# Kernel tuning notes

Hardware: AMD Instinct MI355X
Metric: run time of the kernel (lower is better)

## Reference

```python
"""Hybrid chunk-causal streaming encoder: one inference step for two request groups that share weights.

Layer pattern (DEPTH = 4): even layers run mixers A (chunked gMLP spatial gating, 8 heads) and
B (multi-scale trailing pooling, 4 channel groups) as parallel head groups behind one combined
input projection and one output projection. Odd layers run C (Conformer convolution module) and
D (short gated width-3 convolution) the same way. Every layer is followed by a squared-ReLU MLP.
Pre-RMSNorm before each sub-layer, plain residual adds, final RMSNorm.

Inputs:
  x_prompt      (BATCH, SEQ, D_MODEL)          first SEQ frames of BATCH new streams (positions 0..SEQ-1)
  x_sample      (DEC_BATCH, DEC_SEQ, D_MODEL)  next frames of running streams (positions PAST_LEN..)
  state_pool    (N_EVEN, DEC_BATCH, 15, B_WIDTH)  last 15 pooling-input rows per even layer
  state_conv_c  (N_ODD, DEC_BATCH, 30, C_WIDTH)   last 30 GLU-output rows (width-31 conv) per odd layer
  state_conv_d  (N_ODD, DEC_BATCH, 2, D_WIDTH)    last 2 gated rows (width-3 conv) per odd layer
  followed by all weights.

Output tuple:
  y_prompt        (BATCH, SEQ, D_MODEL)
  y_sample        (DEC_BATCH, DEC_SEQ, D_MODEL)
  new_pool_p      (N_EVEN, BATCH, 15, B_WIDTH)
  new_conv_c_p    (N_ODD, BATCH, 30, C_WIDTH)
  new_conv_d_p    (N_ODD, BATCH, 2, D_WIDTH)
  new_a_v_s       (N_EVEN, DEC_BATCH, DEC_SEQ, A_WIDTH)  normalised v rows of the new 128-block
  new_pool_s      (N_EVEN, DEC_BATCH, 15, B_WIDTH)
  new_conv_c_s    (N_ODD, DEC_BATCH, 30, C_WIDTH)
  new_conv_d_s    (N_ODD, DEC_BATCH, 2, D_WIDTH)
"""
import jax, jax.numpy as jnp
from jax import lax

D_MODEL = 1024
BATCH = 2
SEQ = 8192
DEPTH = 4
DEC_BATCH = 32
DEC_SEQ = 64
PAST_LEN = 4096

CHUNK = 64
N_EVEN = DEPTH - DEPTH // 2
N_ODD = DEPTH // 2
A_HEADS = 8
A_HEAD_DIM = D_MODEL // 16
A_WIDTH = A_HEADS * A_HEAD_DIM
A_BLOCK = 128
POOL_WINDOWS = (2, 4, 8, 16)
B_GROUPS = len(POOL_WINDOWS)
B_GROUP_DIM = D_MODEL // 8
B_WIDTH = B_GROUPS * B_GROUP_DIM
POOL_HIST = max(POOL_WINDOWS) - 1
C_WIDTH = D_MODEL // 2
C_KERNEL = 31
D_WIDTH = D_MODEL // 2
D_KERNEL = 3
EVEN_IN = 2 * A_WIDTH + B_WIDTH
ODD_IN = 2 * C_WIDTH + 3 * D_WIDTH
MIX_WIDTH = A_WIDTH + B_WIDTH
D_FF = 4 * D_MODEL
EPS = 1e-6


def rms_norm(x, g):
    xf = x.astype(jnp.float32)
    y = xf * lax.rsqrt(jnp.mean(xf * xf, axis=-1, keepdims=True) + EPS)
    return (y * g.astype(jnp.float32)).astype(x.dtype)


def layer_norm(x, g, b):
    xf = x.astype(jnp.float32)
    mu = jnp.mean(xf, axis=-1, keepdims=True)
    xc = xf - mu
    y = xc * lax.rsqrt(jnp.mean(xc * xc, axis=-1, keepdims=True) + EPS)
    return (y * g.astype(jnp.float32) + b.astype(jnp.float32)).astype(x.dtype)


def causal_dwconv(x_ext, w):
    c = w.shape[1]
    return lax.conv_general_dilated(
        x_ext, w[:, None, :].astype(x_ext.dtype), window_strides=(1,), padding="VALID",
        dimension_numbers=("NWC", "WIO", "NWC"), feature_group_count=c)


def chunk_gating(u, v, w_s, b_s):
    n, t = v.shape[0], v.shape[1]
    nb = -(-t // A_BLOCK)
    pad = nb * A_BLOCK - t
    vp = jnp.pad(v, ((0, 0), (0, pad), (0, 0), (0, 0))).reshape(n, nb, A_BLOCK, A_HEADS, A_HEAD_DIM)
    cidx = jnp.arange(A_BLOCK) // CHUNK
    mask = (cidx[None, :] <= cidx[:, None]).astype(w_s.dtype)
    mixed = jnp.einsum("hij,nbjhc->nbihc", w_s * mask[None], vp)
    mixed = mixed + b_s.T[None, None, :, :, None]
    mixed = mixed.reshape(n, nb * A_BLOCK, A_HEADS, A_HEAD_DIM)[:, :t]
    return u * mixed


def multiscale_pool(xb_ext, pos0):
    n, te, _ = xb_ext.shape
    t = te - POOL_HIST
    xf = xb_ext.astype(jnp.float32)
    csum = jnp.concatenate([jnp.zeros((n, 1, B_WIDTH), jnp.float32), jnp.cumsum(xf, axis=1)], axis=1)
    pos = pos0 + jnp.arange(t)
    outs = []
    for g, w in enumerate(POOL_WINDOWS):
        cg = csum[..., g * B_GROUP_DIM:(g + 1) * B_GROUP_DIM]
        end = cg[:, POOL_HIST + 1:POOL_HIST + 1 + t]
        start = cg[:, POOL_HIST + 1 - w:POOL_HIST + 1 - w + t]
        cnt = jnp.minimum(w, pos + 1).astype(jnp.float32)[None, :, None]
        outs.append((end - start) / cnt)
    return jnp.concatenate(outs, axis=-1) - xf[:, POOL_HIST:]


def even_mixer(h, pos0, hist_pool, w_in, w_out, a_w_s, a_b_s, a_ln_g, a_ln_b, b_pool_w, b_scale):
    n, t, _ = h.shape
    z = h @ w_in
    a = jax.nn.gelu(z[..., :2 * A_WIDTH])
    u = a[..., :A_WIDTH]
    v = layer_norm(a[..., A_WIDTH:], a_ln_g, a_ln_b)
    ya = chunk_gating(u.reshape(n, t, A_HEADS, A_HEAD_DIM), v.reshape(n, t, A_HEADS, A_HEAD_DIM),
                      a_w_s, a_b_s).reshape(n, t, A_WIDTH)
    xb_ext = jnp.concatenate([hist_pool.astype(z.dtype), z[..., 2 * A_WIDTH:]], axis=1)
    pooled = multiscale_pool(xb_ext, pos0).astype(h.dtype).reshape(n, t, B_GROUPS, B_GROUP_DIM)
    yb = jnp.einsum("ntgc,gcd->ntgd", pooled, b_pool_w).reshape(n, t, B_WIDTH) * b_scale
    y = jnp.concatenate([ya, yb], axis=-1) @ w_out
    return y, v, xb_ext[:, -POOL_HIST:]


def odd_mixer(h, hist_c, hist_d, w_in, w_out, c_conv_w, c_conv_b, c_ln_g, c_ln_b, d_conv_w):
    z = h @ w_in
    c_in = z[..., :C_WIDTH] * jax.nn.sigmoid(z[..., C_WIDTH:2 * C_WIDTH])
    c_ext = jnp.concatenate([hist_c.astype(z.dtype), c_in], axis=1)
    c = causal_dwconv(c_ext, c_conv_w) + c_conv_b
    c = jax.nn.silu(layer_norm(c, c_ln_g, c_ln_b))
    o = 2 * C_WIDTH
    gate_b = z[..., o:o + D_WIDTH]
    gate_c = z[..., o + D_WIDTH:o + 2 * D_WIDTH]
    xt = z[..., o + 2 * D_WIDTH:]
    d_ext = jnp.concatenate([hist_d.astype(z.dtype), gate_c * xt], axis=1)
    d = gate_b * causal_dwconv(d_ext, d_conv_w)
    y = jnp.concatenate([c, d], axis=-1) @ w_out
    return y, c_ext[:, -(C_KERNEL - 1):], d_ext[:, -(D_KERNEL - 1):]


def trunk(x, pos0, hist_pool, hist_c, hist_d, norm_mix_g, norm_ffn_g, final_norm_g,
          w_in_even, w_out_even, a_w_s, a_b_s, a_ln_g, a_ln_b, b_pool_w, b_scale,
          w_in_odd, w_out_odd, c_conv_w, c_conv_b, c_ln_g, c_ln_b, d_conv_w, w_ff1, w_ff2):
    vs, pools, cs, ds = [], [], [], []
    for layer in range(DEPTH):
        i = layer // 2
        h = rms_norm(x, norm_mix_g[layer])
        if layer % 2 == 0:
            y, v_rows, pool_rows = even_mixer(h, pos0, hist_pool[i], w_in_even[i], w_out_even[i],
                                              a_w_s[i], a_b_s[i], a_ln_g[i], a_ln_b[i],
                                              b_pool_w[i], b_scale[i])
            vs.append(v_rows)
            pools.append(pool_rows)
        else:
            y, c_rows, d_rows = odd_mixer(h, hist_c[i], hist_d[i], w_in_odd[i], w_out_odd[i],
                                          c_conv_w[i], c_conv_b[i], c_ln_g[i], c_ln_b[i], d_conv_w[i])
            cs.append(c_rows)
            ds.append(d_rows)
        x = x + y
        h = rms_norm(x, norm_ffn_g[layer])
        x = x + jnp.square(jax.nn.relu(h @ w_ff1[layer])) @ w_ff2[layer]
    return rms_norm(x, final_norm_g), jnp.stack(vs), jnp.stack(pools), jnp.stack(cs), jnp.stack(ds)


def setup_inputs(seed: int = 0) -> dict:
    key = jax.random.key(seed)
    ks = jax.random.split(key, 32)
    f32 = jnp.float32

    def nrm(k, shape, scale):
        return jax.random.normal(k, shape, f32) * scale

    return {
        "x_prompt": nrm(ks[0], (BATCH, SEQ, D_MODEL), 1.0),
        "x_sample": nrm(ks[1], (DEC_BATCH, DEC_SEQ, D_MODEL), 1.0),
        "state_pool": nrm(ks[2], (N_EVEN, DEC_BATCH, POOL_HIST, B_WIDTH), 1.0),
        "state_conv_c": nrm(ks[3], (N_ODD, DEC_BATCH, C_KERNEL - 1, C_WIDTH), 0.5),
        "state_conv_d": nrm(ks[4], (N_ODD, DEC_BATCH, D_KERNEL - 1, D_WIDTH), 1.0),
        "norm_mix_g": 1.0 + nrm(ks[5], (DEPTH, D_MODEL), 0.05),
        "norm_ffn_g": 1.0 + nrm(ks[6], (DEPTH, D_MODEL), 0.05),
        "final_norm_g": 1.0 + nrm(ks[7], (D_MODEL,), 0.05),
        "w_in_even": nrm(ks[8], (N_EVEN, D_MODEL, EVEN_IN), D_MODEL ** -0.5),
        "w_out_even": nrm(ks[9], (N_EVEN, MIX_WIDTH, D_MODEL), 0.5 * MIX_WIDTH ** -0.5),
        "a_w_s": nrm(ks[10], (N_EVEN, A_HEADS, A_BLOCK, A_BLOCK), A_BLOCK ** -0.5),
        "a_b_s": 1.0 + nrm(ks[11], (N_EVEN, A_HEADS, A_BLOCK), 0.05),
        "a_ln_g": 1.0 + nrm(ks[12], (N_EVEN, A_WIDTH), 0.05),
        "a_ln_b": nrm(ks[13], (N_EVEN, A_WIDTH), 0.02),
        "b_pool_w": nrm(ks[14], (N_EVEN, B_GROUPS, B_GROUP_DIM, B_GROUP_DIM), B_GROUP_DIM ** -0.5),
        "b_scale": 1.0 + nrm(ks[15], (N_EVEN, B_WIDTH), 0.1),
        "w_in_odd": nrm(ks[16], (N_ODD, D_MODEL, ODD_IN), D_MODEL ** -0.5),
        "w_out_odd": nrm(ks[17], (N_ODD, MIX_WIDTH, D_MODEL), 0.5 * MIX_WIDTH ** -0.5),
        "c_conv_w": nrm(ks[18], (N_ODD, C_KERNEL, C_WIDTH), C_KERNEL ** -0.5),
        "c_conv_b": nrm(ks[19], (N_ODD, C_WIDTH), 0.02),
        "c_ln_g": 1.0 + nrm(ks[20], (N_ODD, C_WIDTH), 0.05),
        "c_ln_b": nrm(ks[21], (N_ODD, C_WIDTH), 0.02),
        "d_conv_w": nrm(ks[22], (N_ODD, D_KERNEL, D_WIDTH), D_KERNEL ** -0.5),
        "w_ff1": nrm(ks[23], (DEPTH, D_MODEL, D_FF), D_MODEL ** -0.5),
        "w_ff2": nrm(ks[24], (DEPTH, D_FF, D_MODEL), 0.5 * D_FF ** -0.5),
    }


def reference(x_prompt, x_sample, state_pool, state_conv_c, state_conv_d,
              norm_mix_g, norm_ffn_g, final_norm_g,
              w_in_even, w_out_even, a_w_s, a_b_s, a_ln_g, a_ln_b, b_pool_w, b_scale,
              w_in_odd, w_out_odd, c_conv_w, c_conv_b, c_ln_g, c_ln_b, d_conv_w, w_ff1, w_ff2):
    nb = x_prompt.shape[0]
    dt = x_prompt.dtype
    zero_pool = jnp.zeros((N_EVEN, nb, POOL_HIST, B_WIDTH), dt)
    zero_c = jnp.zeros((N_ODD, nb, C_KERNEL - 1, C_WIDTH), dt)
    zero_d = jnp.zeros((N_ODD, nb, D_KERNEL - 1, D_WIDTH), dt)
    y_prompt, _, new_pool_p, new_conv_c_p, new_conv_d_p = trunk(
        x_prompt, 0, zero_pool, zero_c, zero_d, norm_mix_g, norm_ffn_g, final_norm_g,
        w_in_even, w_out_even, a_w_s, a_b_s, a_ln_g, a_ln_b, b_pool_w, b_scale,
        w_in_odd, w_out_odd, c_conv_w, c_conv_b, c_ln_g, c_ln_b, d_conv_w, w_ff1, w_ff2)
    y_sample, new_a_v_s, new_pool_s, new_conv_c_s, new_conv_d_s = trunk(
        x_sample, PAST_LEN, state_pool, state_conv_c, state_conv_d, norm_mix_g, norm_ffn_g, final_norm_g,
        w_in_even, w_out_even, a_w_s, a_b_s, a_ln_g, a_ln_b, b_pool_w, b_scale,
        w_in_odd, w_out_odd, c_conv_w, c_conv_b, c_ln_g, c_ln_b, d_conv_w, w_ff1, w_ff2)
    return (y_prompt, y_sample, new_pool_p, new_conv_c_p, new_conv_d_p,
            new_a_v_s, new_pool_s, new_conv_c_s, new_conv_d_s)
```

## Files before the change

### kernel.hip

```cpp
#include <hip/hip_runtime.h>
#include <hip/hip_cooperative_groups.h>
#include <cstdio>
#include <cstdint>
#ifndef PROBE_SYNC2
#define PROBE_SYNC2 0
#define PROBE_MIX2 0
#define PROBE_CVT2 0
#define PROBE_FF1X2 0
#define PROBE_IN2 0
#define PROBE_OUT2 0
#define PROBE_FF2X2 0
#endif
namespace pg8 {
#define PG8_LAS __attribute__((address_space(3)))
typedef unsigned short bf16_t;
typedef short bf16x8 __attribute__((ext_vector_type(8)));
typedef float f32x4 __attribute__((ext_vector_type(4)));
typedef unsigned u32x4 __attribute__((ext_vector_type(4)));
constexpr int BM = 256, BK = 64, HALF = 128, HTB = HALF * BK * 2  , STAGE_BYTES = 8 * HTB, NXCD = 8, WGM = 8;

__host__ __device__ __forceinline__ int lds_byte(int r, int c) { const int st = (r >> 4) * 2 + (c >> 5), rr = r & 15, cc = c & 31, ob = rr * 64 + cc * 2; return st * 1024 + (ob ^ (((ob >> 9) & 1) << 5)); }
__host__ __device__ __forceinline__ void stage_rc(int b, int& R, int& C) { const int st = b / 1024, sb = b % 1024, swz = sb ^ (((sb >> 9) & 1) << 5); R = (st >> 1) * 16 + swz / 64; C = (st & 1) * 32 + (swz % 64) / 2; }
__host__ __device__ __forceinline__ int perm32(int rho) { const int n = rho >> 4, i = rho & 15; return 8 * (i >> 2) + 4 * n + (i & 3); }

struct Unit { int pm, pn, kt0, nkt, split; };
struct Gemm { const bf16_t* A; const bf16_t* Bt; int M, N, K; };

template <int NN> struct StaticOrderT {
    static constexpr int nM = 72, nN = NN, nwg = nM * nN, nkt_unused = 0;
    int G, c, nkt;
    __host__ __device__ void init(int K, int G_, int c_) { G = G_; c = c_; nkt = K / BK; }
    __host__ __device__ static void tile_of(int L, Unit& u) {
        static_assert(nwg % NXCD == 0 && nM % WGM == 0, "order constants");
        const int q = nwg / NXCD, xcd = L % NXCD, off = L / NXCD, wgid = xcd * q + off;
        const int nig = WGM * nN, gid = wgid / nig, fm = gid * WGM;
        u.pm = fm + ((wgid % nig) % WGM); u.pn = (wgid % nig) / WGM; }
    __host__ __device__ bool next(int i, Unit& u) const {
        const int L = i * G + c; if (L >= nwg) return false;
        tile_of(L, u); u.kt0 = 0; u.nkt = nkt; u.split = -1; return true;
    }
    __device__ __forceinline__ void a_ready(const Unit&) const {}
    __device__ __forceinline__ void done(const Unit&) const {}
};
constexpr int NS = 4;
struct TailOrder256 : StaticOrderT<4> {
    __host__ __device__ bool next(int i, Unit& u) const {
        const bool has_tail = c < 32 * NS, tail_now = has_tail && i == 0, full_now = has_tail ? (i == 1) : (i == 0);
        if (!(tail_now || full_now)) return false;
        tile_of(tail_now ? 256 + c / NS : c, u);
        u.nkt = tail_now ? nkt / NS : nkt; u.split = tail_now ? c % NS : -1; u.kt0 = tail_now ? (c % NS) * (nkt / NS) : 0;
        return true;
    }
};
__device__ __forceinline__ unsigned cvt_pk_bf16(float lo, float hi) { unsigned r; asm volatile("v_cvt_pk_bf16_f32 %0, %1, %2" : "=v"(r) : "v"(lo), "v"(hi)); return r; }
typedef float f32x2 __attribute__((ext_vector_type(2)));
constexpr float NORM_EPS = 1e-6f;
constexpr size_t EPI_WS_XB = (size_t)26 << 20, EPI_WS_SS = (size_t)206 << 20, EPI_WS_PART = (size_t)218 << 20, EPI_WS_CNT = (size_t)250 << 20;
typedef float f32x2e __attribute__((ext_vector_type(2)));
__device__ __forceinline__ float gelu_tanh(float v) {
    const float z = v * (1.0f + 0.044715f * v * v) * (-1.5957691216f * 1.4426950409f);
    return v * __builtin_amdgcn_rcpf(1.0f + __builtin_amdgcn_exp2f(z));
}
__device__ __forceinline__ float sigm(float g) { return __builtin_amdgcn_rcpf(1.0f + __builtin_amdgcn_exp2f(g * -1.4426950409f)); }
__device__ __forceinline__ float row_rstd(const float* ss, int row, int fq) {
    const f32x4 sp = *(const f32x4*)(ss + (size_t)row * 16 + fq * 4); float sr = (sp[0] + sp[1]) + (sp[2] + sp[3]); sr += __shfl_xor(sr, 16); sr += __shfl_xor(sr, 32);
    return __builtin_amdgcn_rsqf(sr * (1.0f / 1024.0f) + NORM_EPS);
}
__device__ __forceinline__ void row_rstd8(const float* ss, int row0, int fq, float (&rs)[2][4]) {
    f32x4 sp[2][4];
#pragma unroll
    for (int ai = 0; ai < 2; ++ai)
#pragma unroll
        for (int m = 0; m < 4; ++m) sp[ai][m] = *(const f32x4*)(ss + (size_t)(row0 + ai * HALF + m * 16) * 16 + fq * 4);
    asm volatile("" ::: "memory");
#pragma unroll
    for (int ai = 0; ai < 2; ++ai)
#pragma unroll
        for (int m = 0; m < 4; ++m) { float sr = (sp[ai][m][0] + sp[ai][m][1]) + (sp[ai][m][2] + sp[ai][m][3]); sr += __shfl_xor(sr, 16); sr += __shfl_xor(sr, 32);
            rs[ai][m] = __builtin_amdgcn_rsqf(sr * (1.0f / 1024.0f) + NORM_EPS); }
}
template <int MODE> struct EpiAct {
    static constexpr bool PERM = true, AFTER_DRAIN = false;
    bf16_t* O; int ldc; const float* ss; float* vst;
    __device__ __forceinline__ void operator()(f32x4 (&acc)[2][2][4][2], const Unit& u, int wr, int wc, int fr_, int fq_, int wid, int lane_) const {
// ... 265 lines not shown
#undef PG8_BAR
#undef PG8_SCHED
}
}

namespace cg = cooperative_groups;
#define GAS __attribute__((address_space(1)))
#define LAS __attribute__((address_space(3)))
typedef unsigned short bf16;
typedef unsigned v4u __attribute__((ext_vector_type(4)));
typedef unsigned v2u __attribute__((ext_vector_type(2)));
typedef float f32x4 __attribute__((ext_vector_type(4)));
typedef float f32x2 __attribute__((ext_vector_type(2)));
typedef short bf16x8 __attribute__((ext_vector_type(8)));

constexpr int NWAVES = 8, NTHR = 512;
constexpr int D = 1024, MP = 16384, MS = 2048, M = MP + MS, FF = 4096, EVEN_IN = 1536, ODD_IN = 2560, SEQ = 8192;
constexpr float EPS = 1e-6f;
constexpr int LDS_BYTES = 147456;
constexpr size_t MiB = 1u << 20;
constexpr size_t WS_SS = 206 * MiB;
constexpr size_t WS_WIN = 1 * MiB;
constexpr size_t WS_WOUT = 6 * MiB;
constexpr size_t WS_WFF1 = 10 * MiB;
constexpr size_t WS_WFF2 = 18 * MiB;
constexpr size_t WS_XB = 26 * MiB;
constexpr size_t WS_H = 62 * MiB;
constexpr size_t WS_Z = WS_H;
constexpr size_t WS_MIX = 152 * MiB;
constexpr size_t WS_PART = 218 * MiB;
constexpr size_t WS_CNT = 250 * MiB;
constexpr size_t CNT_BYTES = 8 * 256 * 4;
constexpr size_t WS_BAR = WS_CNT + CNT_BYTES;
constexpr size_t ZERO_BYTES = 24576;
constexpr size_t WS_VST = 251 * MiB;
constexpr size_t WS_END = 253 * MiB;
static_assert(pg8::NS == 4, "partial buffer sized for 4 slices");
static_assert(pg8::EPI_WS_XB == WS_XB && pg8::EPI_WS_SS == WS_SS && pg8::EPI_WS_PART == WS_PART && pg8::EPI_WS_CNT == WS_CNT, "epilogue view of the d_ws map");
constexpr size_t O_Y = 0, O_POOL_P = (size_t)M * D, O_CC_P = O_POOL_P + 2 * 2 * 15 * 512, O_CD_P = O_CC_P + 2 * 2 * 30 * 512, O_AV_S = O_CD_P + 2 * 2 * 2 * 512,
                 O_POOL_S = O_AV_S + (size_t)2 * 32 * 64 * 512, O_CC_S = O_POOL_S + 2 * 32 * 15 * 512, O_CD_S = O_CC_S + 2 * 32 * 30 * 512, O_END = O_CD_S + 2 * 32 * 2 * 512;
static_assert(O_END == 22607872, "output size");

__device__ __forceinline__ float wave_sum(float v) {
#pragma unroll
    for (int o = 1; o < 64; o <<= 1) v += __shfl_xor(v, o);
    return v;
}
__device__ __forceinline__ unsigned pk2(float lo, float hi) { return pg8::cvt_pk_bf16(lo, hi); }
__device__ __forceinline__ float bflo(unsigned w) { return __uint_as_float(w << 16); }
__device__ __forceinline__ float bfhi(unsigned w) { return __uint_as_float(w & 0xffff0000u); }
__device__ __forceinline__ void unpack8(const v4u w, f32x4& a, f32x4& b) { a = (f32x4){bflo(w.x), bfhi(w.x), bflo(w.y), bfhi(w.y)}; b = (f32x4){bflo(w.z), bfhi(w.z), bflo(w.w), bfhi(w.w)}; }
__device__ __forceinline__ v4u pack8(const f32x4 a, const f32x4 b) { v4u w; w.x = pk2(a[0], a[1]); w.y = pk2(a[2], a[3]); w.z = pk2(b[0], b[1]); w.w = pk2(b[2], b[3]); return w; }
__device__ __forceinline__ float sigmoidf_(float g) { return __builtin_amdgcn_rcpf(1.0f + __builtin_amdgcn_exp2f(g * -1.4426950409f)); }

__device__ __forceinline__ int odd_src_col(int n0) { const int p = n0 >> 8, hf = (n0 >> 7) & 1, j = n0 & 127; return p < 4 ? hf * 512 + 128 * p + j : (p < 8 ? 1536 + hf * 512 + 128 * (p - 4) + j : 1024 + (n0 - 2048)); }
__device__ __forceinline__ void cvt_item(const float* W, int K, int N, const float* gk, bf16* WT, LAS float* scr, int item, int lane, bool remap = false) {
    const int nblk = N / 32, kb = item / nblk, nb = item % nblk, k0 = 64 * kb, n0 = 32 * nb, s0 = remap ? odd_src_col(n0) : n0;
#pragma unroll 1
    for (int hb = 0; hb < 2; ++hb) {
        float wv[16]; const float* wp = W + (size_t)(k0 + 32 * hb + (lane >> 5)) * N + s0 + (lane & 31);
#pragma unroll
        for (int i = 0; i < 16; ++i) wv[i] = wp[(size_t)(2 * i) * N];
#pragma unroll
        for (int i = 0; i < 16; ++i) { const int kk = 32 * hb + 2 * i + (lane >> 5); float w = wv[i]; if (gk) w *= gk[k0 + kk]; scr[kk * 33 + (lane & 31)] = w; }
    }
    asm volatile("s_waitcnt lgkmcnt(0)" ::: "memory");
    const int c = lane & 7;
#pragma unroll
    for (int j = 0; j < 4; ++j) { const int n = (lane >> 3) + 8 * j; const LAS float* s = scr + (8 * c) * 33 + n;
        v4u o; o.x = pk2(s[0 * 33], s[1 * 33]); o.y = pk2(s[2 * 33], s[3 * 33]); o.z = pk2(s[4 * 33], s[5 * 33]); o.w = pk2(s[6 * 33], s[7 * 33]);
        *(v4u*)(WT + (size_t)(n0 + n) * K + k0 + 8 * c) = o; }
    asm volatile("s_waitcnt lgkmcnt(0)" ::: "memory");
}
__device__ __forceinline__ void fold_item(const float* Wo, const float* pw, const float* bs, bf16* WT, LAS float* scr, int item, int lane) {
    const int nb = item & 31, ch = (item >> 5) & 1, g = item >> 6, n0 = nb * 32, c = ch * 64 + lane;
    { const int n = lane & 31, dh = lane >> 5; const float* wp = Wo + (size_t)(512 + g * 128 + dh) * 1024 + n0 + n; const float* sp = bs + g * 128 + dh;
#pragma unroll 1
      for (int b = 0; b < 4; ++b) { float wv[16], sv[16];
#pragma unroll
          for (int i = 0; i < 16; ++i) { wv[i] = wp[(size_t)(2 * (b * 16 + i)) * 1024]; sv[i] = sp[2 * (b * 16 + i)]; }
#pragma unroll
          for (int i = 0; i < 16; ++i) scr[(2 * (b * 16 + i) + dh) * 32 + n] = wv[i] * sv[i]; } }
    asm volatile("s_waitcnt lgkmcnt(0)" ::: "memory");
    f32x4 acc[8];
#pragma unroll
// ... 40 lines not shown
    } else if (kind == 2) cvt_item(A->in[23] + (size_t)layer * D * FF, D, FF, A->in[6] + layer * D, (bf16*)(ws + WS_WFF1), scr, item, lane);
    else cvt_item(A->in[24] + (size_t)layer * FF * D, FF, D, nullptr, (bf16*)(ws + WS_WFF2), scr, item, lane);
}
__device__ __forceinline__ void cvt_run(CArgs A, int nk, int k0, int l0, int k1, int l1, int k2, int l2, int k3, int l3, LAS unsigned char* lds, int gw, int NGW, int wave, int lane) {
    LAS float* scr = (LAS float*)(lds + wave * 16384);
    const int c0 = cvt_count(k0, l0), c1 = nk > 1 ? cvt_count(k1, l1) : 0, c2 = nk > 2 ? cvt_count(k2, l2) : 0, c3 = nk > 3 ? cvt_count(k3, l3) : 0;
    const int tot = c0 + c1 + c2 + c3;
    for (int it = gw; it < tot; it += NGW) {
        int r = it;
        if (r < c0) { cvt_do(A, k0, l0, r, scr, lane); continue; } r -= c0;
        if (r < c1) { cvt_do(A, k1, l1, r, scr, lane); continue; } r -= c1;
        if (r < c2) { cvt_do(A, k2, l2, r, scr, lane); continue; } r -= c2;
        cvt_do(A, k3, l3, r, scr, lane);
    }
}

constexpr int VS_STRIDE = 66;
constexpr int ZE = 1536;
template <int WIN> __device__ __forceinline__ void pool_rows(const bf16* Z, bf16* MIX, const float* hist, float* pout, int rbase, int tfirst, int lr0, int colx, bool sample, bool lastchunk) {
    v4u x[WIN + 7];
#pragma unroll
    for (int k = 0; k < WIN + 7; ++k) { const int t = tfirst - WIN + 1 + k;
        if (t >= 0) x[k] = *(const v4u*)(Z + (size_t)(rbase + t) * ZE + 1024 + colx);
        else if (sample) { const float* hp = hist + (size_t)(15 + t) * 512; x[k] = pack8(*(const f32x4*)hp, *(const f32x4*)(hp + 4)); }
        else x[k] = (v4u){0u, 0u, 0u, 0u}; }
    f32x4 s0 = (f32x4){0.f, 0.f, 0.f, 0.f}, s1 = s0;
#pragma unroll
    for (int k = 0; k < WIN; ++k) { f32x4 a, b; unpack8(x[k], a, b); s0 += a; s1 += b; }
#pragma unroll
    for (int i = 0; i < 8; ++i) {
        const int t = tfirst + i; f32x4 xa, xb; unpack8(x[WIN - 1 + i], xa, xb);
        const int cnti = sample ? WIN : (t + 1 < WIN ? t + 1 : WIN);
        const float inv = 1.0f / (float)cnti;
        *(v4u*)(MIX + (size_t)(rbase + t) * D + 512 + colx) = pack8(s0 * inv - xa, s1 * inv - xb);
        if (lastchunk && lr0 + i >= 49) { float* po = pout + (size_t)(lr0 + i - 49) * 512; *(f32x4*)po = xa; *(f32x4*)(po + 4) = xb; }
        if (i < 7) { f32x4 na, nb, oa, ob; unpack8(x[WIN + i], na, nb); unpack8(x[i], oa, ob); s0 += na - oa; s1 += nb - ob; }
    }
}
__device__ __forceinline__ void even_unit(CArgs A, int ie, int q, LAS unsigned char* lds, int tid, int wave, int lane) {
    const bf16* Z = (const bf16*)(A->ws + WS_Z); bf16* MIX = (bf16*)(A->ws + WS_MIX); const float* VST = (const float*)(A->ws + WS_VST);
    const int row0 = q * 64; const bool sample = row0 >= MP;
    int t0, half, seq;
    if (!sample) { t0 = row0 & (SEQ - 1); half = (t0 >> 6) & 1; seq = row0 >> 13; } else { t0 = 0; half = 0; seq = (row0 - MP) >> 6; }
    const int nj = 64 * (half + 1), jrow0 = row0 - 64 * half, ioff = 64 * half;
    LAS f32x2* stat = (LAS f32x2*)(lds + 8 * 128 * VS_STRIDE * 2);
    LAS bf16* Vs = (LAS bf16*)lds + wave * 128 * VS_STRIDE;
    __syncthreads();
    if (tid < nj) {
        const float* vp = VST + (size_t)(jrow0 + tid) * 16;
        const f32x4 p0 = *(const f32x4*)vp, p1 = *(const f32x4*)(vp + 4), p2 = *(const f32x4*)(vp + 8), p3 = *(const f32x4*)(vp + 12);
        const float s = ((p0[0] + p0[2]) + (p1[0] + p1[2])) + ((p2[0] + p2[2]) + (p3[0] + p3[2])), qq = ((p0[1] + p0[3]) + (p1[1] + p1[3])) + ((p2[1] + p2[3]) + (p3[1] + p3[3]));
        const float mean = s * (1.0f / 512.0f), var = fmaxf(qq * (1.0f / 512.0f) - mean * mean, 0.f);
        stat[tid] = (f32x2){mean, __builtin_amdgcn_rsqf(var + EPS)};
    }
    __syncthreads();
    const int h = wave;
    {
        const int c8 = (lane & 7) * 8;
        const float* gp = A->in[12] + ie * 512 + h * 64 + c8; const float* bp = A->in[13] + ie * 512 + h * 64 + c8;
        const f32x4 g0 = *(const f32x4*)gp, g1 = *(const f32x4*)(gp + 4), b0 = *(const f32x4*)bp, b1 = *(const f32x4*)(bp + 4);
        for (int bb = 0; bb < nj / 64; ++bb) {
            v4u w[8];
#pragma unroll
            for (int i = 0; i < 8; ++i) w[i] = *(const v4u*)(Z + (size_t)(jrow0 + bb * 64 + i * 8 + (lane >> 3)) * ZE + 512 + h * 64 + c8);
#pragma unroll
            for (int i = 0; i < 8; ++i) {
                const int r = bb * 64 + i * 8 + (lane >> 3); f32x4 a, b; unpack8(w[i], a, b);
// ... 21 lines not shown
#pragma unroll
            for (int ct = 0; ct < 4; ++ct) uw[it][ct] = *(const v2u*)(Z + (size_t)(row0 + it * 16 + fr) * ZE + h * 64 + ct * 16 + 4 * fq); }
        f32x4 wn[4][2];
#pragma unroll
        for (int it = 0; it < 4; ++it) { wn[it][0] = *(const f32x4*)(Wh + it * 16 * 128); wn[it][1] = *(const f32x4*)(Wh + it * 16 * 128 + 4); }
        const int nks = nj / 32;
        for (int ks = 0; ks < nks; ++ks) {
            bf16x8 av[4], bv[4];
#pragma unroll
            for (int it = 0; it < 4; ++it) { const v4u pk = pack8(wn[it][0], wn[it][1]); bv[it] = __builtin_bit_cast(bf16x8, pk); }
            if (ks + 1 < nks) {
#pragma unroll
                for (int it = 0; it < 4; ++it) { wn[it][0] = *(const f32x4*)(Wh + it * 16 * 128 + (ks + 1) * 32); wn[it][1] = *(const f32x4*)(Wh + it * 16 * 128 + (ks + 1) * 32 + 4); } }
#pragma unroll
            for (int ct = 0; ct < 4; ++ct) {
                const LAS bf16* p = Vs + (ks * 32 + 8 * fq) * VS_STRIDE + ct * 16 + fr;
#pragma unroll
                for (int e = 0; e < 8; ++e) av[ct][e] = (short)p[e * VS_STRIDE];
            }
#pragma unroll
            for (int ct = 0; ct < 4; ++ct)
#pragma unroll
                for (int it = 0; it < 4; ++it) acc[ct][it] = __builtin_amdgcn_mfma_f32_16x16x32_bf16(av[ct], bv[it], acc[ct][it], 0, 0, 0);
        }
#pragma unroll
        for (int it = 0; it < 4; ++it) {
            const int row = row0 + it * 16 + fr;
#pragma unroll
            for (int ct = 0; ct < 4; ++ct) {
                const int col = h * 64 + ct * 16 + 4 * fq;
                const f32x4 uu = (f32x4){bflo(uw[it][ct].x), bfhi(uw[it][ct].x), bflo(uw[it][ct].y), bfhi(uw[it][ct].y)};
                const f32x4 y = uu * (acc[ct][it] + bias[it]);
                v2u o; o.x = pk2(y[0], y[1]); o.y = pk2(y[2], y[3]);
                *(v2u*)(MIX + (size_t)row * D + col) = o;
            }
        }
    }
    {
        const int g = wave & 3, rh = wave >> 2, cb = lane & 15, rs = lane >> 4;
        const int colx = g * 128 + cb * 8;
        const int rbase = row0 - t0;
        const bool lastchunk = sample || (t0 == SEQ - 64);
        const float* hist = A->in[2] + ((size_t)(ie * 32 + seq) * 15) * 512 + colx;
        float* pout = sample ? (A->out + O_POOL_S + ((size_t)(ie * 32 + seq) * 15) * 512 + colx) : (A->out + O_POOL_P + ((size_t)(ie * 2 + seq) * 15) * 512 + colx);
        const int lr0 = 32 * rh + 8 * rs, tfirst = t0 + lr0;
        if (g == 0) pool_rows<2>(Z, MIX, hist, pout, rbase, tfirst, lr0, colx, sample, lastchunk);
        else if (g == 1) pool_rows<4>(Z, MIX, hist, pout, rbase, tfirst, lr0, colx, sample, lastchunk);
        else if (g == 2) pool_rows<8>(Z, MIX, hist, pout, rbase, tfirst, lr0, colx, sample, lastchunk);
        else pool_rows<16>(Z, MIX, hist, pout, rbase, tfirst, lr0, colx, sample, lastchunk);
    }
}

__device__ __forceinline__ void odd_unit(CArgs A, int io, int q, LAS unsigned char* lds, int tid, int wave, int lane) {
    const bf16* Z = (const bf16*)(A->ws + WS_Z); bf16* MIX = (bf16*)(A->ws + WS_MIX);
    const int row0 = q * 64; const bool sample = row0 >= MP;
    int t0, seq;
    if (!sample) { t0 = row0 & (SEQ - 1); seq = row0 >> 13; } else { t0 = 0; seq = (row0 - MP) >> 6; }
    const int rbase = row0 - t0; const int T = sample ? 64 : SEQ; const bool lastchunk = sample || (t0 == SEQ - 64);
    LAS bf16* cin = (LAS bf16*)lds;
    LAS float* cbuf = (LAS float*)(lds + 94 * 1024);
    {
        const int cb = tid & 63, rg = tid >> 6, ch = cb * 8;
        const float* dw = A->in[22] + (size_t)io * 3 * 512 + ch;
        const f32x4 w0a = *(const f32x4*)dw, w0b = *(const f32x4*)(dw + 4), w1a = *(const f32x4*)(dw + 512), w1b = *(const f32x4*)(dw + 516), w2a = *(const f32x4*)(dw + 1024), w2b = *(const f32x4*)(dw + 1028);
        const float* hd = A->in[4] + ((size_t)(io * 32 + seq) * 2) * 512 + ch;
        float* dout = sample ? (A->out + O_CD_S + ((size_t)(io * 32 + seq) * 2) * 512 + ch) : (A->out + O_CD_P + ((size_t)(io * 2 + seq) * 2) * 512 + ch);
        const int tf = t0 + 8 * rg;
        v4u dgw[10], gbw[8];
#pragma unroll
        for (int k = 0; k < 10; ++k) { const int t = tf - 2 + k;
            if (t >= 0) dgw[k] = *(const v4u*)(Z + (size_t)(rbase + t) * ZE + 1024 + ch);
            else if (sample) { const float* hp = hd + (size_t)(2 + t) * 512; dgw[k] = pack8(*(const f32x4*)hp, *(const f32x4*)(hp + 4)); }
            else dgw[k] = (v4u){0u, 0u, 0u, 0u}; }
#pragma unroll
        for (int i = 0; i < 8; ++i) gbw[i] = *(const v4u*)(Z + (size_t)(rbase + tf + i) * ZE + 512 + ch);
        f32x4 m2a, m2b, m1a, m1b; unpack8(dgw[0], m2a, m2b); unpack8(dgw[1], m1a, m1b);
#pragma unroll
        for (int i = 0; i < 8; ++i) {
            const int t = tf + i; f32x4 da, db, ga, gb; unpack8(dgw[2 + i], da, db); unpack8(gbw[i], ga, gb);
            const f32x4 ya = ga * (w0a * m2a + w1a * m1a + w2a * da), yb = gb * (w0b * m2b + w1b * m1b + w2b * db);
            *(v4u*)(MIX + (size_t)(rbase + t) * D + 512 + ch) = pack8(ya, yb);
            const int lr = 8 * rg + i;
            if (lastchunk && lr >= 62) { float* po = dout + (size_t)(lr - 62) * 512; *(f32x4*)po = da; *(f32x4*)(po + 4) = db; }
            m2a = m1a; m2b = m1b; m1a = da; m1b = db;
        }
    }
    __syncthreads();
    {
        const float* hc = A->in[3] + ((size_t)(io * 32 + seq) * 30) * 512;
        float* cout = sample ? (A->out + O_CC_S + ((size_t)(io * 32 + seq) * 30) * 512) : (A->out + O_CC_P + ((size_t)(io * 2 + seq) * 30) * 512);
        for (int base = tid; base < 94 * 64; base += 4 * NTHR) {
            v4u w[4];
#pragma unroll
            for (int u = 0; u < 4; ++u) { const int item = base + u * NTHR, lr = item >> 6, cb = item & 63, t = t0 + lr - 30;
                if (item < 94 * 64 && t >= 0) w[u] = *(const v4u*)(Z + (size_t)(rbase + t) * ZE + cb * 8);
                else if (item < 94 * 64 && sample) { const float* hp = hc + (size_t)(30 + t) * 512 + cb * 8; w[u] = pack8(*(const f32x4*)hp, *(const f32x4*)(hp + 4)); }
                else w[u] = (v4u){0u, 0u, 0u, 0u}; }
#pragma unroll
            for (int u = 0; u < 4; ++u) { const int item = base + u * NTHR, lr = item >> 6, cb = item & 63, t = t0 + lr - 30;
                if (item < 94 * 64) {
                    *(LAS v4u*)(cin + lr * 512 + cb * 8) = w[u];
                    if (lastchunk && lr >= 30 && t >= T - 30) { f32x4 a, b; unpack8(w[u], a, b); float* po = cout + (size_t)(t - (T - 30)) * 512 + cb * 8; *(f32x4*)po = a; *(f32x4*)(po + 4) = b; } } }
        }
    }
    __syncthreads();
    {
        const int cp = tid & 255, rq = tid >> 8;
        f32x2 w[31];
#pragma unroll
        for (int k = 0; k < 31; ++k) w[k] = *(const f32x2*)(A->in[18] + ((size_t)io * 31 + k) * 512 + 2 * cp);
        const f32x2 cbias = *(const f32x2*)(A->in[19] + io * 512 + 2 * cp);
        const float* lg = A->in[20] + io * 512 + lane * 8; const float* lb = A->in[21] + io * 512 + lane * 8;
        const f32x4 g0 = *(const f32x4*)lg, g1 = *(const f32x4*)(lg + 4), b0 = *(const f32x4*)lb, b1 = *(const f32x4*)(lb + 4);
        for (int sb = 0; sb < 4; ++sb) {
            const int r0 = 16 * sb + 8 * rq;
            f32x2 acc[8];
#pragma unroll
            for (int i = 0; i < 8; ++i) acc[i] = cbias;
#pragma unroll
            for (int j = 0; j < 38; ++j) { const unsigned xw = *(const LAS unsigned*)(cin + (r0 + j) * 512 + 2 * cp); const f32x2 x = (f32x2){bflo(xw), bfhi(xw)};
#pragma unroll
                for (int i = 0; i < 8; ++i) { if (j - i >= 0 && j - i < 31) acc[i] += w[j - i] * x; } }
#pragma unroll
            for (int i = 0; i < 8; ++i) *(LAS f32x2*)(cbuf + (8 * rq + i) * 512 + 2 * cp) = acc[i];
            __syncthreads();
#pragma unroll
            for (int rr = 0; rr < 2; ++rr) {
                const int lr = 2 * wave + rr;
                f32x4 a = *(const LAS f32x4*)(cbuf + lr * 512 + lane * 8), b = *(const LAS f32x4*)(cbuf + lr * 512 + lane * 8 + 4);
                const float s = wave_sum((a[0] + a[1]) + (a[2] + a[3]) + (b[0] + b[1]) + (b[2] + b[3]));
                const float mean = s * (1.0f / 512.0f);
                a = a - mean; b = b - mean;
                const float qq = wave_sum((a[0] * a[0] + a[1] * a[1]) + (a[2] * a[2] + a[3] * a[3]) + (b[0] * b[0] + b[1] * b[1]) + (b[2] * b[2] + b[3] * b[3]));
                const float rstd = __builtin_amdgcn_rsqf(qq * (1.0f / 512.0f) + EPS);
                a = a * rstd * g0 + b0; b = b * rstd * g1 + b1;
#pragma unroll
                for (int e = 0; e < 4; ++e) { a[e] = a[e] * sigmoidf_(a[e]); b[e] = b[e] * sigmoidf_(b[e]); }
                *(v4u*)(MIX + (size_t)(row0 + 16 * sb + lr) * D + lane * 8) = pack8(a, b);
            }
            __syncthreads();
        }
    }
}

#define RLX_AGENT __ATOMIC_RELAXED, __HIP_MEMORY_SCOPE_AGENT
#define XB_TMO      128
#define XB_XCNT(j)  (256  + 64 * (j))
#define XB_XSUB(j)  (1280 + 64 * (j))
#define XB_XGEN(j)  (2304 + 64 * (j))
#define XB_TOP      3328
#define XB_TOPGEN   3392
#define XCD_BAR_WORDS 3456
#define XB_SPIN_CAP (1u << 18)

__device__ __forceinline__ unsigned xb_ld(unsigned* p)              { return __hip_atomic_load(p, __ATOMIC_RELAXED, __HIP_MEMORY_SCOPE_AGENT); }
__device__ __forceinline__ unsigned xb_add(unsigned* p, unsigned v) { return __hip_atomic_fetch_add(p, v, __ATOMIC_RELAXED, __HIP_MEMORY_SCOPE_AGENT); }
__device__ __forceinline__ unsigned xb_xcc_id() { return (unsigned)__builtin_amdgcn_s_getreg((3 << 11) | 20) & 0xFu; }
#define XB_SPIN(cond, bar) do { unsigned _sp = 0; while (cond) { __builtin_amdgcn_s_sleep(1); \
    if ((++_sp & 255u) == 0u) { if (xb_ld(&(bar)[XB_TMO])) break; if (_sp > XB_SPIN_CAP) { atomicAdd(&(bar)[XB_TMO], 1u); break; } } } } while (0)

struct XcdBarrier {
    unsigned* bar; unsigned x;
    volatile LAS unsigned* st;
};

__device__ __forceinline__ XcdBarrier xcd_barrier_post(unsigned* bar, volatile LAS unsigned* st) {
    XcdBarrier b; b.bar = bar; b.x = xb_xcc_id(); b.st = st;
    if (threadIdx.x == 0) (void)xb_add(&bar[XB_XCNT(b.x)], 1u);
    return b;
}
__device__ __forceinline__ void xcd_barrier_complete(unsigned* bar, unsigned x, unsigned& nloc, unsigned& nx) {
// ... 64 lines not shown
        PHASE_BEGIN();
        cvt_run(A, 2, 0, 0, 1, 0, 0, 0, 0, 0, lds, gw, NGW, wave, lane);
        for (int m0 = gw; m0 < M; m0 += 3 * NGW) {
            f32x4 v[3][4];
#pragma unroll
            for (int r = 0; r < 3; ++r) { const int m = m0 + r * NGW; if (m < M) { const float* src = (m < MP) ? (A->in[0] + (size_t)m * D) : (A->in[1] + (size_t)(m - MP) * D);
#pragma unroll
                for (int j = 0; j < 4; ++j) v[r][j] = *(const f32x4*)(src + (lane + 64 * j) * 4); } }
#pragma unroll
            for (int r = 0; r < 3; ++r) { const int m = m0 + r * NGW; if (m < M) { float s2 = 0.f;
#pragma unroll
                for (int j = 0; j < 4; ++j) { s2 += (v[r][j][0] * v[r][j][0] + v[r][j][1] * v[r][j][1]) + (v[r][j][2] * v[r][j][2] + v[r][j][3] * v[r][j][3]);
                    v2u o; o.x = pk2(v[r][j][0], v[r][j][1]); o.y = pk2(v[r][j][2], v[r][j][3]); *(v2u*)(XB + (size_t)m * D + (lane + 64 * j) * 4) = o; }
                s2 = wave_sum(s2);
                if (lane < 4) *(f32x4*)(SS + (size_t)m * 16 + lane * 4) = (f32x4){lane == 0 ? s2 : 0.f, 0.f, 0.f, 0.f}; } }
        }
    }
    GRID_SYNC_CG();

#pragma unroll 1
    for (int layer = 0; layer < 4; ++layer) {
        const int i2 = layer >> 1; const bool odd = layer & 1;
#pragma unroll 1
        for (int rep = 0; rep < 1 + PROBE_IN2; ++rep) {
        if (!odd) { PHASE_BEGIN(); pg8::Gemm g{XB, (const bf16*)(ws + WS_WIN), M, EVEN_IN, D}; pg8::StaticOrderT<6> S; S.init(D, G, bx);
            pg8::EpiAct<0> E{(bf16*)(ws + WS_Z), EVEN_IN, SS + (size_t)(2 * layer) * M * 16, (float*)(ws + WS_VST)};
            pg8::gemm_phase<pg8::EpiAct<0>, pg8::StaticOrderT<6>, true, true>(lds, g, S, E, tid); }
        else { PHASE_BEGIN(); pg8::Gemm g{XB, (const bf16*)(ws + WS_WIN), M, ODD_IN, D}; pg8::StaticOrderT<10> S; S.init(D, G, bx);
            pg8::EpiOdd E{(bf16*)(ws + WS_Z), SS + (size_t)(2 * layer) * M * 16};
            pg8::gemm_phase<pg8::EpiOdd, pg8::StaticOrderT<10>, true, true>(lds, g, S, E, tid); } }
        GRID_SYNC();
#pragma unroll 1
        for (int rep = 0; rep < 1 + PROBE_MIX2; ++rep) {
        if (!odd) { PHASE_BEGIN(); for (int q = bx; q < M / 64; q += G) even_unit(A, i2, q, lds, tid, wave, lane); }
        else { PHASE_BEGIN(); for (int q = bx; q < M / 64; q += G) odd_unit(A, i2, q, lds, tid, wave, lane); }
        __syncthreads(); }
#pragma unroll 1
        for (int rep = 0; rep < 1 + PROBE_CVT2; ++rep)
        { PHASE_BEGIN();
          const bool skew = (G == 256); const int cgw = skew ? gw - 32 * NWAVES : gw, cng = skew ? NGW - 32 * NWAVES : NGW;
          if (cgw >= 0 && layer == 0) cvt_run(A, 1, 2, 0, 0, 0, 0, 0, 0, 0, lds, cgw, cng, wave, lane); }
        GRID_SYNC();
#pragma unroll 1
        for (int rep = 0; rep < 1 + PROBE_OUT2; ++rep)
        { PHASE_BEGIN(); pg8::Gemm g{(const bf16*)(ws + WS_MIX), (const bf16*)(ws + WS_WOUT + (size_t)(layer & 1) * 2 * MiB), M, D, D}; pg8::EpiRes E{X, ws, 2 * layer};
#if PROBE_OUT2 || PROBE_FF2X2
          E.dry = rep < PROBE_OUT2;
#endif

          if (G == 256) { pg8::TailOrder256 S; S.init(D, G, bx); pg8::gemm_phase<pg8::EpiRes, pg8::TailOrder256, true, true>(lds, g, S, E, tid); }
          else { pg8::StaticOrderT<4> S; S.init(D, G, bx); pg8::gemm_phase<pg8::EpiRes, pg8::StaticOrderT<4>, true, true>(lds, g, S, E, tid); } }
        { PHASE_BEGIN();
          if (G == 256 && bx >= 128) pg8::tail_job(X, ws, 2 * layer, (bx - 128) * NWAVES + wave, lane);
          const bool skew = (G == 256); const int cgw = skew ? gw - 128 * NWAVES : gw, cng = skew ? NGW - 128 * NWAVES : NGW;
          if (cgw >= 0) { if (layer < 3) cvt_run(A, 2, 3, layer, 0, layer + 1, 0, 0, 0, 0, lds, cgw, cng, wave, lane); else cvt_run(A, 1, 3, layer, 0, 0, 0, 0, 0, 0, lds, cgw, cng, wave, lane); } }
        GRID_SYNC();
#pragma unroll 1
        for (int rep = 0; rep < 1 + PROBE_FF1X2; ++rep)
        { PHASE_BEGIN(); pg8::Gemm g{XB, (const bf16*)(ws + WS_WFF1), M, FF, D}; pg8::StaticOrderT<16> S; S.init(D, G, bx);
          pg8::EpiAct<2> E{(bf16*)(ws + WS_H), FF, SS + (size_t)(2 * layer + 1) * M * 16, nullptr};
          pg8::gemm_phase<pg8::EpiAct<2>, pg8::StaticOrderT<16>, true, true>(lds, g, S, E, tid); }
        GRID_SYNC();
#pragma unroll 1
        for (int rep = 0; rep < 1 + PROBE_FF2X2; ++rep)
        { PHASE_BEGIN(); pg8::Gemm g{(const bf16*)(ws + WS_H), (const bf16*)(ws + WS_WFF2), M, D, FF}; pg8::EpiRes E{X, ws, 2 * layer + 1};
#if PROBE_OUT2 || PROBE_FF2X2
          E.dry = rep < PROBE_FF2X2;
#endif

          if (G == 256) { pg8::TailOrder256 S; S.init(FF, G, bx); pg8::gemm_phase<pg8::EpiRes, pg8::TailOrder256, true, true>(lds, g, S, E, tid); }
          else { pg8::StaticOrderT<4> S; S.init(FF, G, bx); pg8::gemm_phase<pg8::EpiRes, pg8::StaticOrderT<4>, true, true>(lds, g, S, E, tid); } }
        { PHASE_BEGIN(); if (G == 256 && bx >= 128) pg8::tail_job(X, ws, 2 * layer + 1, (bx - 128) * NWAVES + wave, lane); }
        if (layer < 3) { PHASE_BEGIN();
          const bool skew = (G == 256); const int cgw = skew ? gw - 128 * NWAVES : gw, cng = skew ? NGW - 128 * NWAVES : NGW;
          if (cgw >= 0) cvt_run(A, 2, 1, layer + 1, 2, layer + 1, 0, 0, 0, 0, lds, cgw, cng, wave, lane); }
        GRID_SYNC();
    }
    {
        PHASE_BEGIN();
        const float* fg = A->in[7]; const float* ss = SS + (size_t)8 * M * 16;
        f32x4 gv[4];
#pragma unroll
        for (int j = 0; j < 4; ++j) gv[j] = *(const f32x4*)(fg + (lane + 64 * j) * 4);
// ... 38 lines not shown
```

Measured before the change: 2.285 ms.

## Replace mixer-to-out-projection grid barrier with per-row-block ready counters

For the 256-block grid, the mixer phase now publishes a per-256-row ready counter after each 64-row unit, and the out-projection GEMM waits on that counter per M tile instead of a full grid sync. Mixer outputs are stored with write-through (sc1) stores so the consumer sees them. Mixer units are also reassigned so the blocks that start the GEMM tail finish their mixer work first, and the layer-0 weight conversion is moved onto the remaining blocks. This removes one grid-wide barrier per layer and lets GEMM tiles start early, at the cost of spin-waits, a bounded spin that could silently proceed on timeout, and more complex ordering assumptions.

New measurement: 2.238 ms. 1.02x faster.

```diff
diff --git a/kernel.hip b/kernel.hip
--- a/kernel.hip
+++ b/kernel.hip
@@ -50,6 +50,18 @@
         tile_of(tail_now ? 256 + c / NS : c, u);
         u.nkt = tail_now ? nkt / NS : nkt; u.split = tail_now ? c % NS : -1; u.kt0 = tail_now ? (c % NS) * (nkt / NS) : 0;
         return true;
+    }
+};
+template <class Base> struct Counted : Base {
+    const unsigned* ready; unsigned need;
+    __device__ __forceinline__ void a_ready(const Unit& u) const {
+        if (threadIdx.x < 64) {
+            unsigned spins = 0;
+            while ((unsigned)__builtin_amdgcn_readfirstlane((int)__hip_atomic_load(ready + u.pm, __ATOMIC_RELAXED, __HIP_MEMORY_SCOPE_AGENT)) < need) { __builtin_amdgcn_s_sleep(2); if (++spins > (1u << 22)) break; }
+            __builtin_amdgcn_fence(__ATOMIC_ACQUIRE, "agent");
+            asm volatile("s_waitcnt vmcnt(0)" ::: "memory");
+        }
+        asm volatile("" ::: "memory"); __builtin_amdgcn_s_barrier(); asm volatile("" ::: "memory");
     }
 };
 __device__ __forceinline__ unsigned cvt_pk_bf16(float lo, float hi) { unsigned r; asm volatile("v_cvt_pk_bf16_f32 %0, %1, %2" : "=v"(r) : "v"(lo), "v"(hi)); return r; }
@@ -381,7 +393,9 @@
 constexpr size_t WS_CNT = 250 * MiB;
 constexpr size_t CNT_BYTES = 8 * 256 * 4;
 constexpr size_t WS_BAR = WS_CNT + CNT_BYTES;
+constexpr size_t WS_RDY = WS_CNT + 22528;
 constexpr size_t ZERO_BYTES = 24576;
+static_assert(WS_BAR + 3456 * 4 <= WS_RDY && WS_RDY + 4 * 72 * 4 <= WS_CNT + ZERO_BYTES, "control words inside the memset region");
 constexpr size_t WS_VST = 251 * MiB;
 constexpr size_t WS_END = 253 * MiB;
 static_assert(pg8::NS == 4, "partial buffer sized for 4 slices");
@@ -400,6 +414,8 @@
 __device__ __forceinline__ float bfhi(unsigned w) { return __uint_as_float(w & 0xffff0000u); }
 __device__ __forceinline__ void unpack8(const v4u w, f32x4& a, f32x4& b) { a = (f32x4){bflo(w.x), bfhi(w.x), bflo(w.y), bfhi(w.y)}; b = (f32x4){bflo(w.z), bfhi(w.z), bflo(w.w), bfhi(w.w)}; }
 __device__ __forceinline__ v4u pack8(const f32x4 a, const f32x4 b) { v4u w; w.x = pk2(a[0], a[1]); w.y = pk2(a[2], a[3]); w.z = pk2(b[0], b[1]); w.w = pk2(b[2], b[3]); return w; }
+__device__ __forceinline__ void st_wt16(bf16* p, const v4u v) { asm volatile("global_store_dwordx4 %0, %1, off sc1" :: "v"(p), "v"(v) : "memory"); }
+__device__ __forceinline__ void st_wt8(bf16* p, const v2u v) { asm volatile("global_store_dwordx2 %0, %1, off sc1" :: "v"(p), "v"(v) : "memory"); }
 __device__ __forceinline__ float sigmoidf_(float g) { return __builtin_amdgcn_rcpf(1.0f + __builtin_amdgcn_exp2f(g * -1.4426950409f)); }
 
 __device__ __forceinline__ int odd_src_col(int n0) { const int p = n0 >> 8, hf = (n0 >> 7) & 1, j = n0 & 127; return p < 4 ? hf * 512 + 128 * p + j : (p < 8 ? 1536 + hf * 512 + 128 * (p - 4) + j : 1024 + (n0 - 2048)); }
@@ -506,7 +522,7 @@
         const int t = tfirst + i; f32x4 xa, xb; unpack8(x[WIN - 1 + i], xa, xb);
         const int cnti = sample ? WIN : (t + 1 < WIN ? t + 1 : WIN);
         const float inv = 1.0f / (float)cnti;
-        *(v4u*)(MIX + (size_t)(rbase + t) * D + 512 + colx) = pack8(s0 * inv - xa, s1 * inv - xb);
+        st_wt16(MIX + (size_t)(rbase + t) * D + 512 + colx, pack8(s0 * inv - xa, s1 * inv - xb));
         if (lastchunk && lr0 + i >= 49) { float* po = pout + (size_t)(lr0 + i - 49) * 512; *(f32x4*)po = xa; *(f32x4*)(po + 4) = xb; }
         if (i < 7) { f32x4 na, nb, oa, ob; unpack8(x[WIN + i], na, nb); unpack8(x[i], oa, ob); s0 += na - oa; s1 += nb - ob; }
     }
@@ -594,7 +610,7 @@
                 const f32x4 uu = (f32x4){bflo(uw[it][ct].x), bfhi(uw[it][ct].x), bflo(uw[it][ct].y), bfhi(uw[it][ct].y)};
                 const f32x4 y = uu * (acc[ct][it] + bias[it]);
                 v2u o; o.x = pk2(y[0], y[1]); o.y = pk2(y[2], y[3]);
-                *(v2u*)(MIX + (size_t)row * D + col) = o;
+                st_wt8(MIX + (size_t)row * D + col, o);
             }
         }
     }
@@ -641,7 +657,7 @@
         for (int i = 0; i < 8; ++i) {
             const int t = tf + i; f32x4 da, db, ga, gb; unpack8(dgw[2 + i], da, db); unpack8(gbw[i], ga, gb);
             const f32x4 ya = ga * (w0a * m2a + w1a * m1a + w2a * da), yb = gb * (w0b * m2b + w1b * m1b + w2b * db);
-            *(v4u*)(MIX + (size_t)(rbase + t) * D + 512 + ch) = pack8(ya, yb);
+            st_wt16(MIX + (size_t)(rbase + t) * D + 512 + ch, pack8(ya, yb));
             const int lr = 8 * rg + i;
             if (lastchunk && lr >= 62) { float* po = dout + (size_t)(lr - 62) * 512; *(f32x4*)po = da; *(f32x4*)(po + 4) = db; }
             m2a = m1a; m2b = m1b; m1a = da; m1b = db;
@@ -698,7 +714,7 @@
                 a = a * rstd * g0 + b0; b = b * rstd * g1 + b1;
 #pragma unroll
                 for (int e = 0; e < 4; ++e) { a[e] = a[e] * sigmoidf_(a[e]); b[e] = b[e] * sigmoidf_(b[e]); }
-                *(v4u*)(MIX + (size_t)(row0 + 16 * sb + lr) * D + lane * 8) = pack8(a, b);
+                st_wt16(MIX + (size_t)(row0 + 16 * sb + lr) * D + lane * 8, pack8(a, b));
             }
             __syncthreads();
         }
@@ -829,15 +845,21 @@
         GRID_SYNC();
 #pragma unroll 1
         for (int rep = 0; rep < 1 + PROBE_MIX2; ++rep) {
-        if (!odd) { PHASE_BEGIN(); for (int q = bx; q < M / 64; q += G) even_unit(A, i2, q, lds, tid, wave, lane); }
-        else { PHASE_BEGIN(); for (int q = bx; q < M / 64; q += G) odd_unit(A, i2, q, lds, tid, wave, lane); }
+        { PHASE_BEGIN(); unsigned* rdy = (unsigned*)(ws + WS_RDY) + layer * 72; const int nu = M / 64;
+          for (int k = 0; k < 2; ++k) { int q;
+              if (G == 256) { if (k == 0) q = bx + 32; else { if (bx < 224) break; q = bx - 224; } }
+              else { q = bx + k * G; if (k == 1) { for (int q2 = q; q2 < nu; q2 += G) { if (!odd) even_unit(A, i2, q2, lds, tid, wave, lane); else odd_unit(A, i2, q2, lds, tid, wave, lane);
+                          asm volatile("s_waitcnt vmcnt(0)" ::: "memory"); __syncthreads(); if (tid == 0) __hip_atomic_fetch_add(rdy + (q2 >> 2), 1u, __ATOMIC_RELAXED, __HIP_MEMORY_SCOPE_AGENT); } break; } if (q >= nu) break; }
+              if (!odd) even_unit(A, i2, q, lds, tid, wave, lane); else odd_unit(A, i2, q, lds, tid, wave, lane);
+              asm volatile("s_waitcnt vmcnt(0)" ::: "memory"); __syncthreads();
+              if (tid == 0) __hip_atomic_fetch_add(rdy + (q >> 2), 1u, __ATOMIC_RELAXED, __HIP_MEMORY_SCOPE_AGENT); } }
         __syncthreads(); }
 #pragma unroll 1
         for (int rep = 0; rep < 1 + PROBE_CVT2; ++rep)
         { PHASE_BEGIN();
-          const bool skew = (G == 256); const int cgw = skew ? gw - 32 * NWAVES : gw, cng = skew ? NGW - 32 * NWAVES : NGW;
-          if (cgw >= 0 && layer == 0) cvt_run(A, 1, 2, 0, 0, 0, 0, 0, 0, 0, lds, cgw, cng, wave, lane); }
-        GRID_SYNC();
+          const bool skew = (G == 256); const int cng = skew ? NGW - 32 * NWAVES : NGW;
+          if ((!skew || bx < 224) && layer == 0) cvt_run(A, 1, 2, 0, 0, 0, 0, 0, 0, 0, lds, gw, cng, wave, lane); }
+        if (G != 256) GRID_SYNC();
 #pragma unroll 1
         for (int rep = 0; rep < 1 + PROBE_OUT2; ++rep)
         { PHASE_BEGIN(); pg8::Gemm g{(const bf16*)(ws + WS_MIX), (const bf16*)(ws + WS_WOUT + (size_t)(layer & 1) * 2 * MiB), M, D, D}; pg8::EpiRes E{X, ws, 2 * layer};
@@ -845,7 +867,8 @@
           E.dry = rep < PROBE_OUT2;
 #endif
 
-          if (G == 256) { pg8::TailOrder256 S; S.init(D, G, bx); pg8::gemm_phase<pg8::EpiRes, pg8::TailOrder256, true, true>(lds, g, S, E, tid); }
+          if (G == 256) { pg8::Counted<pg8::TailOrder256> S; S.init(D, G, bx); S.ready = (const unsigned*)(ws + WS_RDY) + layer * 72; S.need = 4u;
+              pg8::gemm_phase<pg8::EpiRes, pg8::Counted<pg8::TailOrder256>, true, true>(lds, g, S, E, tid); }
           else { pg8::StaticOrderT<4> S; S.init(D, G, bx); pg8::gemm_phase<pg8::EpiRes, pg8::StaticOrderT<4>, true, true>(lds, g, S, E, tid); } }
         { PHASE_BEGIN();
           if (G == 256 && bx >= 128) pg8::tail_job(X, ws, 2 * layer, (bx - 128) * NWAVES + wave, lane);
```
